# Optimization experiments

Measured on AMD Instinct MI355X. Metric: run time of the kernel, lower is better.

The kernel has to match this reference:

```python
import jax, jax.numpy as jnp
from jax import lax

D_MODEL = 1024
BATCH = 32
SEQ = 256
DEPTH = 4
DEC_BATCH = 4
DEC_SEQ = 4096
PAST_LEN = 256

GRID_W = 64
N_MIXERS = 3
D_INNER = D_MODEL
RMS_EPS = 1e-6
RWKV_HEAD = 64
RWKV_HEADS = D_INNER // RWKV_HEAD
DECAY_LORA = 64
ICL_LORA = 64
GN_EPS = 64e-5
HEAD_DIM = 64
N_HEADS = D_INNER // HEAD_DIM
KV_HEADS = 4
Q_PER_KV = N_HEADS // KV_HEADS
ROPE_FREQS = HEAD_DIM // 4
ROPE_BASE = 10000.0
Q_BLOCK = 128
ATTN_IN_COLS = (N_HEADS + 2 * KV_HEADS) * HEAD_DIM + D_INNER
CONV_W = 3
N_LAYERS_A = (DEPTH + 2) // 3
N_LAYERS_B = (DEPTH + 1) // 3
N_LAYERS_C = DEPTH // 3


def rmsnorm(x, w):
    x32 = x.astype(jnp.float32)
    y = x32 * lax.rsqrt(jnp.mean(x32 * x32, axis=-1, keepdims=True) + RMS_EPS)
    return (y * w.astype(jnp.float32)).astype(x.dtype)


def neighbours(x):
    z = jnp.zeros_like(x[:, :1])
    prev = jnp.concatenate([z, x[:, :-1]], axis=1)
    nxt = jnp.concatenate([x[:, 1:], z], axis=1)
    return prev, nxt


def axial_rope_tables(rows):
    row = jnp.repeat(jnp.arange(rows), GRID_W)
    col = jnp.tile(jnp.arange(GRID_W), rows)
    inv = ROPE_BASE ** (-jnp.arange(ROPE_FREQS, dtype=jnp.float32) / ROPE_FREQS)
    ang = jnp.stack([row, col], axis=-1).astype(jnp.float32)[:, :, None] * inv
    return jnp.cos(ang), jnp.sin(ang)


def rope2d(x, cos, sin):
    xa = x.astype(jnp.float32).reshape(x.shape[:-1] + (2, 2, ROPE_FREQS))
    x1, x2 = xa[..., 0, :], xa[..., 1, :]
    c, s = cos[:, None], sin[:, None]
    out = jnp.stack([x1 * c - x2 * s, x2 * c + x1 * s], axis=-2)
    return out.reshape(x.shape).astype(x.dtype)


def block_attention(q, k, v):
    b, s = q.shape[:2]
    nb = s // Q_BLOCK
    qb = q.reshape(b, nb, Q_BLOCK, KV_HEADS, Q_PER_KV, HEAD_DIM).swapaxes(0, 1)
    scale = HEAD_DIM ** -0.5

    def one_block(qi):
        sc = jnp.einsum('bqkgd,btkd->bkgqt', qi, k).astype(jnp.float32) * scale
        pr = jax.nn.softmax(sc, axis=-1).astype(v.dtype)
        return jnp.einsum('bkgqt,btkd->bqkgd', pr, v)

    o = lax.map(one_block, qb)
    return o.swapaxes(0, 1).reshape(b, s, N_HEADS * HEAD_DIM)


def bidir_delta_scan(r, w, k, v, kk, a, s0):
    def orient(t):
        return jnp.concatenate([t[:, :, :1], jnp.flip(t[:, :, 1:], axis=1)], axis=2)

    xs = tuple(jnp.moveaxis(orient(t), 1, 0) for t in (r, w, k, v, kk, a))

    def step(S, inp):
        r_t, w_t, k_t, v_t, kk_t, a_t = inp
        sa = jnp.einsum('bdhvk,bdhk->bdhv', S, -kk_t)
        S = (S * w_t[..., None, :] + sa[..., None] * (kk_t * a_t)[..., None, :]
             + v_t[..., None] * k_t[..., None, :])
        return S, jnp.einsum('bdhvk,bdhk->bdhv', S, r_t)

    s_final, ys = lax.scan(step, s0, xs)
    return orient(jnp.moveaxis(ys, 0, 1)), s_final


def rwkv_mixer(h, p, j, s0):
    b, s, _ = h.shape
    prev, nxt = neighbours(h)
    xx = 0.5 * (prev + nxt) - h
    xs = h[:, :, None, :] + xx[:, :, None, :] * p['rwkv_mu'][j]
    rkvg = jnp.einsum('bsmd,mde->bsme', xs[:, :, :4], p['rwkv_w_in'][j])
    r, k, v, g = rkvg[:, :, 0], rkvg[:, :, 1], rkvg[:, :, 2], rkvg[:, :, 3]
    xw, xa = xs[:, :, 4], xs[:, :, 5]
    lw = p['rwkv_decay0'][j] + jnp.einsum(
        'bszr,zre->bsze', jnp.tanh(jnp.einsum('bsd,zdr->bszr', xw, p['rwkv_decay1'][j])), p['rwkv_decay2'][j])
    decay = jnp.exp(-jnp.exp(-jax.nn.softplus(-lw.astype(jnp.float32)) - 0.5))
    icl = jax.nn.sigmoid((p['rwkv_icl0'][j] + jnp.einsum(
        'bszr,zre->bsze', jnp.einsum('bsd,zdr->bszr', xa, p['rwkv_icl1'][j]), p['rwkv_icl2'][j])).astype(jnp.float32))

    def heads(t):
        return t.reshape(t.shape[:-1] + (RWKV_HEADS, RWKV_HEAD)).astype(jnp.float32)

    kk = heads(k * p['rwkv_k_k'][j])
    kk = kk / jnp.maximum(jnp.sqrt(jnp.sum(kk * kk, axis=-1, keepdims=True)), 1e-12)
    k_dir = k[:, :, None].astype(jnp.float32) * (1.0 + (icl - 1.0) * p['rwkv_k_a'][j].astype(jnp.float32))
    r_h, v_h, k_h, w_h, a_h = heads(r), heads(v), heads(k_dir), heads(decay), heads(icl)

    def two(t):
        return jnp.broadcast_to(t[:, :, None], (b, s, 2) + t.shape[2:])

    y, s_final = bidir_delta_scan(two(r_h), w_h, k_h, two(v_h), two(kk), a_h, s0)
    y = y.sum(axis=2)
    mu = jnp.mean(y, axis=-1, keepdims=True)
    var = jnp.mean(jnp.square(y - mu), axis=-1, keepdims=True)
    y = ((y - mu) * lax.rsqrt(var + GN_EPS)).reshape(b, s, D_INNER)
    y = y * p['rwkv_gn_w'][j].astype(jnp.float32) + p['rwkv_gn_b'][j].astype(jnp.float32)
    bonus = (jnp.sum(r_h[:, :, None] * k_h * p['rwkv_r_k'][j].astype(jnp.float32), axis=-1, keepdims=True)
             * v_h[:, :, None]).sum(axis=2).reshape(b, s, D_INNER)
    out = ((y + bonus) * jax.nn.silu(g.astype(jnp.float32))).astype(h.dtype)
    return out @ p['rwkv_w_out'][j], s_final.astype(h.dtype)


def attn_qkvg(h, p, j):
    b, s, _ = h.shape
    nq, nk = N_HEADS * HEAD_DIM, KV_HEADS * HEAD_DIM
    proj = h @ p['attn_w_in'][j]
    q = rmsnorm(proj[..., :nq].reshape(b, s, N_HEADS, HEAD_DIM), p['attn_q_norm'][j])
    k = rmsnorm(proj[..., nq:nq + nk].reshape(b, s, KV_HEADS, HEAD_DIM), p['attn_k_norm'][j])
    v = proj[..., nq + nk:nq + 2 * nk].reshape(b, s, KV_HEADS, HEAD_DIM)
    g = proj[..., nq + 2 * nk:]
    return q, k, v, g


def attn_context(h, p, j):
    q, k, v, g = attn_qkvg(h, p, j)
    o = block_attention(q, k, v)
    return (o * jax.nn.silu(g)) @ p['attn_w_out'][j], (k, v)


def attn_latent(h, p, j, k_ctx, v_ctx, cos, sin):
    q, k, v, g = attn_qkvg(h, p, j)
    q, k = rope2d(q, cos, sin), rope2d(k, cos, sin)
    k_all = jnp.concatenate([k, k_ctx.astype(k.dtype)], axis=1)
    v_all = jnp.concatenate([v, v_ctx.astype(v.dtype)], axis=1)
    o = block_attention(q, k_all, v_all)
    return (o * jax.nn.silu(g)) @ p['attn_w_out'][j]


def conv_mixer(h, p, j):
    proj = h @ p['conv_w_in'][j]
    bg, cg, u, g = jnp.split(proj, 4, axis=-1)
    u = cg * u
    prev, nxt = neighbours(u)
    w = p['conv_w'][j]
    u = prev * w[0] + u * w[1] + nxt * w[2] + p['conv_b'][j]
    return (bg * u * jax.nn.silu(g)) @ p['conv_w_out'][j]


def sublayer(x, cond, p, i, mixer_fn):
    ada = jax.nn.silu(cond) @ p['w_ada'][i] + p['b_ada'][i]
    shift, scale, gate = jnp.split(ada[:, None, :], 3, axis=-1)
    h = rmsnorm(x, p['norm_pre'][i]) * (1.0 + scale) + shift
    m, extra = mixer_fn(h)
    return x + gate * rmsnorm(m, p['norm_post'][i]), extra


def setup_inputs(seed: int = 0) -> dict:
    key = jax.random.key(seed)
    ks = iter(jax.random.split(key, 64))
    D, E = D_MODEL, D_INNER

    def nrm(shape, scale):
        return jax.random.normal(next(ks), shape, jnp.float32) * scale

    def uni(shape):
        return jax.random.uniform(next(ks), shape, jnp.float32)

    return {
        'x_prompt': nrm((BATCH, SEQ, D), 1.0),
        'x_sample': nrm((DEC_BATCH, DEC_SEQ, D), 1.0),
        'state_rwkv': nrm((DEC_BATCH, N_LAYERS_A, 2, RWKV_HEADS, RWKV_HEAD, RWKV_HEAD), 0.3),
        'cache_k': nrm((DEC_BATCH, N_LAYERS_B, PAST_LEN, KV_HEADS, HEAD_DIM), 1.0),
        'cache_v': nrm((DEC_BATCH, N_LAYERS_B, PAST_LEN, KV_HEADS, HEAD_DIM), 1.0),
        'c': nrm((DEC_BATCH, D), 1.0),
        'c_ctx': nrm((D,), 1.0),
        'norm_pre': 1.0 + nrm((DEPTH, D), 0.02),
        'norm_post': 1.0 + nrm((DEPTH, D), 0.02),
        'w_ada': nrm((DEPTH, D, 3 * D), 0.5 * D ** -0.5),
        'b_ada': nrm((DEPTH, 3 * D), 0.02),
        'rwkv_mu': uni((N_LAYERS_A, 6, D)),
        'rwkv_w_in': nrm((N_LAYERS_A, 4, D, E), D ** -0.5),
        'rwkv_decay0': nrm((N_LAYERS_A, 2, E), 0.5),
        'rwkv_decay1': nrm((N_LAYERS_A, 2, D, DECAY_LORA), D ** -0.5),
        'rwkv_decay2': nrm((N_LAYERS_A, 2, DECAY_LORA, E), 0.3 * DECAY_LORA ** -0.5),
        'rwkv_icl0': nrm((N_LAYERS_A, 2, E), 0.5),
        'rwkv_icl1': nrm((N_LAYERS_A, 2, D, ICL_LORA), D ** -0.5),
        'rwkv_icl2': nrm((N_LAYERS_A, 2, ICL_LORA, E), 0.3 * ICL_LORA ** -0.5),
        'rwkv_k_k': 0.85 + nrm((N_LAYERS_A, E), 0.02),
        'rwkv_k_a': 1.0 + nrm((N_LAYERS_A, E), 0.02),
        'rwkv_r_k': nrm((N_LAYERS_A, RWKV_HEADS, RWKV_HEAD), 0.1),
        'rwkv_gn_w': 1.0 + nrm((N_LAYERS_A, E), 0.02),
        'rwkv_gn_b': nrm((N_LAYERS_A, E), 0.02),
        'rwkv_w_out': nrm((N_LAYERS_A, E, D), E ** -0.5),
        'attn_w_in': nrm((N_LAYERS_B, D, ATTN_IN_COLS), D ** -0.5),
        'attn_q_norm': 1.0 + nrm((N_LAYERS_B, HEAD_DIM), 0.02),
        'attn_k_norm': 1.0 + nrm((N_LAYERS_B, HEAD_DIM), 0.02),
        'attn_w_out': nrm((N_LAYERS_B, E, D), E ** -0.5),
        'conv_w_in': nrm((N_LAYERS_C, D, 4 * E), D ** -0.5),
        'conv_w': nrm((N_LAYERS_C, CONV_W, E), CONV_W ** -0.5),
        'conv_b': nrm((N_LAYERS_C, E), 0.02),
        'conv_w_out': nrm((N_LAYERS_C, E, D), E ** -0.5),
    }


def reference(x_prompt, x_sample, state_rwkv, cache_k, cache_v, c, c_ctx,
              norm_pre, norm_post, w_ada, b_ada,
              rwkv_mu, rwkv_w_in, rwkv_decay0, rwkv_decay1, rwkv_decay2,
              rwkv_icl0, rwkv_icl1, rwkv_icl2, rwkv_k_k, rwkv_k_a, rwkv_r_k,
              rwkv_gn_w, rwkv_gn_b, rwkv_w_out,
              attn_w_in, attn_q_norm, attn_k_norm, attn_w_out,
              conv_w_in, conv_w, conv_b, conv_w_out):
# ... rest of the reference not shown
```

## Files before the change

### kernel.hip

```cpp
#include <hip/hip_runtime.h>
#include <hip/hip_cooperative_groups.h>
#include <cstdio>
namespace cg = cooperative_groups;

typedef unsigned short bf16_t;
using bf16x8 = __attribute__((ext_vector_type(8))) short;
using f32x16 = __attribute__((ext_vector_type(16))) float;
using u32x4 = __attribute__((ext_vector_type(4))) unsigned;
using u32x2 = __attribute__((ext_vector_type(2))) unsigned;

#define NT 512
#ifndef REP_GEMM
#define REP_GEMM 1
#endif
#ifndef REP_SCAN
#define REP_SCAN 1
#endif
#ifndef REP_ATTN
#define REP_ATTN 1
#endif
#ifndef REP_SYNC
#define REP_SYNC 1
#endif
#define DI __device__ __forceinline__
// ... 342 lines not shown
      } else if (nt < 12) {
        const int kvh = (nt - 10) * 2 + hh;
        if (g == 0) {
          float* cv = p.out + OUT_CV + (size_t)t * 256 + kvh * 64;
#pragma unroll
          for (int q = 0; q < 16; ++q) *(float4*)(cv + 4 * q) = make_float4(x[4 * q], x[4 * q + 1], x[4 * q + 2], x[4 * q + 3]);
        }
        bf16_t* vt = slots + 4 * SLOT_ELEMS + SLOT_ELEMS / 2 + ((size_t)(b * 4 + kvh) * 64) * Ltot + s;
        { size_t vo = 0;
#pragma unroll
        for (int d = 0; d < 64; ++d) { vt[vo] = (bf16_t)f2bf(x[d]); vo += Ltot; asm volatile("" : "+v"(vo)); } }
      } else {
        bf16_t* dg = slots + 3 * SLOT_ELEMS + (size_t)t * 1024 + (nt - 12) * 128 + hh * 64;
#pragma unroll
        for (int q = 0; q < 8; ++q) { u32x4 o; o[0] = pack2(x[8 * q], x[8 * q + 1]); o[1] = pack2(x[8 * q + 2], x[8 * q + 3]); o[2] = pack2(x[8 * q + 4], x[8 * q + 5]); o[3] = pack2(x[8 * q + 6], x[8 * q + 7]); *(u32x4*)(dg + 8 * q) = o; }
      }
    }
    __syncthreads();
  }
}

DI u32x4 cat8(const u32x2 lo, const u32x2 hi) { u32x4 v; v[0] = lo[0]; v[1] = lo[1]; v[2] = hi[0]; v[3] = hi[1]; return v; }
DI void phase_scan(const P& p, int g, int jl, unsigned char* lds) {
  const int tid = otid(), lane = tid & 63, wave = tid >> 6, r = lane & 31, h = lane >> 5;
  const int L = g ? 4096 : 256, B = g ? 4 : 32, nsc = L >> 5;
  float* sR = (float*)lds; float* sW = sR + 2048; float* sKD = sW + 2048; float* sKK = sKD + 2048; float* sKKA = sKK + 2048;
  bf16_t* sHW = (bf16_t*)(lds + 40960); bf16_t* sHA = (bf16_t*)(lds + 45568);
  bf16_t* oAL = (bf16_t*)(lds + 50176); bf16_t* oRH = (bf16_t*)(lds + 54784); bf16_t* oBE = (bf16_t*)(lds + 59392); bf16_t* oGA = (bf16_t*)(lds + 64000);
  bf16_t* oBEt = (bf16_t*)(lds + 68608); bf16_t* oGAt = (bf16_t*)(lds + 73728); bf16_t* oUt = (bf16_t*)(lds + 78848); bf16_t* oZt = (bf16_t*)(lds + 83968);
  float* Bm = (float*)(lds + 89088); float* RHS = (float*)(lds + 93696); float* lamC = (float*)(lds + 101888); float* sP = (float*)(lds + 102144);
  unsigned char* frag = lds + 104192;
  const bf16_t* slots = (const bf16_t*)(p.ws + WS_SLOT);
  const bf16_t* Rg = slots + 1 * SLOT_ELEMS; const bf16_t* Kg = slots + 2 * SLOT_ELEMS; const bf16_t* Vg = slots + 3 * SLOT_ELEMS;
  const bf16_t* hid = (const bf16_t*)(p.ws + WS_HID);
  float* bon = (float*)(p.ws + WS_BON);
  const int ntasks = B * 32;
  for (int task = blockIdx.x; task < ntasks; task += gridDim.x) {
    const int z = task & 1, head = (task >> 1) & 15, b = task >> 5;
    bf16_t* Yg = (bf16_t*)(p.ws + WS_SLOT) + (z ? 0 : 5) * SLOT_ELEMS;
    const int mat = (wave >> 1) & 1, ntt = wave & 1;
    unsigned char* lfr = lds + 110336 + (wave & 3) * 4096;
    if (wave >= 4) {
      const float* W2 = (mat ? p.in[18] : p.in[15]) + (size_t)(jl * 2 + z) * 65536 + head * 64 + 32 * ntt + r;
#pragma unroll
      for (int kk = 0; kk < 4; ++kk) { u32x4 pk;
#pragma unroll
        for (int j = 0; j < 4; ++j) pk[j] = pack2(W2[(size_t)(16 * kk + 8 * h + 2 * j) * 1024], W2[(size_t)(16 * kk + 8 * h + 2 * j + 1) * 1024]);
        *(u32x4*)(lfr + (kk * 64 + lane) * 16) = pk; }
    }
    const float bias = (mat ? p.in[16] : p.in[13])[(jl * 2 + z) * 1024 + head * 64 + 32 * ntt + r];
    const float kkc = p.in[19][jl * 1024 + head * 64 + lane], kac = p.in[20][jl * 1024 + head * 64 + lane], rkc = p.in[21][jl * 1024 + head * 64 + lane];
    f32x16 st0, st1;
#pragma unroll
    for (int q = 0; q < 16; ++q) { st0[q] = 0.f; st1[q] = 0.f; }
    const size_t stbase = ((((size_t)(b * 2 + jl) * 2 + z) * 16 + head) * 64 + (32 * (wave & 1) + r)) * 64;
    if (g && wave < 2) {
#pragma unroll
      for (int gq = 0; gq < 4; ++gq) {
        const float4 s0 = *(const float4*)(p.in[2] + stbase + 8 * gq + 4 * h), s1 = *(const float4*)(p.in[2] + stbase + 32 + 8 * gq + 4 * h);
        st0[4 * gq] = s0.x; st0[4 * gq + 1] = s0.y; st0[4 * gq + 2] = s0.z; st0[4 * gq + 3] = s0.w;
        st1[4 * gq] = s1.x; st1[4 * gq + 1] = s1.y; st1[4 * gq + 2] = s1.z; st1[4 * gq + 3] = s1.w;
      }
    }
    u32x4 pre[5];
    const int ht = tid - 256;
#define SCAN_LOAD(sc_)                                                                                    \
    { const int ht2 = otid() - 256;                                                                       \
    _Pragma("unroll") for (int i = 0; i < 5; ++i) {                                                       \
      const int id = ht2 + 256 * i;                                                                       \
      const int arr = id >> 8, s = (id >> 3) & 31, cc = (id & 7) * 8;                                     \
      const int tl = z ? (L - 1 - ((sc_) * 32 + s)) : ((sc_) * 32 + s);                                   \
      const size_t tok = (size_t)b * L + tl;                                                              \
      if (arr < 3) pre[i] = *(const u32x4*)((arr == 0 ? Rg : (arr == 1 ? Kg : Vg)) + tok * 1024 + head * 64 + cc); \
      else pre[i] = *(const u32x4*)(hid + tok * 256 + (arr - 3) * 128 + z * 64 + cc);                     \
    } }
#define NQ(t_) ((((t_) + 3) / 4 + 1) / 2)
#define SOLVE_ROWS(T0, T1)                                                                                \
    _Pragma("unroll") for (int t = (T0); t < (T1); ++t) {                                                 \
      if (t + 2 < 32) {                                                                                   \
        n2rhs = RHo[(t + 2) * 64];                                                                        \
        _Pragma("unroll") for (int q = 0; q < NQ(t + 2); ++q) { const f4v q4 = *(const __attribute__((address_space(3))) f4v*)(Bmo + (t + 2) * 36 + 8 * q); nc8[q] = make_float4(q4[0], q4[1], q4[2], q4[3]); } \
      }                                                                                                   \
      float a0s = crhs * mh, a1s = 0.f;                                                                   \
      _Pragma("unroll") for (int q = 0; q < NQ(t); ++q) {                                                 \
        a0s -= cb[q].x * zv[4 * q]; a1s -= cb[q].y * zv[4 * q + 1]; a0s -= cb[q].z * zv[4 * q + 2]; a1s -= cb[q].w * zv[4 * q + 3]; } \
      float zt = xhalf_sum(a0s + a1s);                                                                    \
      asm volatile("" : "+v"(zt) :: "memory");                                                            \
      zv[4 * (t >> 3) + (t & 3)] = ((((t >> 2) & 1) == h)) ? zt : zv[4 * (t >> 3) + (t & 3)];             \
      crhs = nrhs; nrhs = n2rhs;                                                                          \
      _Pragma("unroll") for (int q = 0; q < 4; ++q) { cb[q] = nb8[q]; nb8[q] = nc8[q]; }                  \
    }
    typedef float f4v __attribute__((ext_vector_type(4)));
    if (wave >= 4) { SCAN_LOAD(0) }
    for (int sc = -1; sc < nsc; ++sc) {
      const bool st_on = sc >= 0, hl_on = sc + 1 < nsc;
      bf16_t* oUc = (bf16_t*)(lds + ((sc & 1) ? 126720 : 78848));
      bf16_t* oUn = (bf16_t*)(lds + ((sc & 1) ? 78848 : 126720));
      f32x16 y0;
      const int vloc = 32 * (wave & 1) + r;
      if (st_on) {
      {
        const int k = lane, tq = wave;
        float wq[4];
#pragma unroll
        for (int j = 0; j < 4; ++j) wq[j] = sW[(4 * tq + j) * 64 + k];
        sP[tq * 64 + k] = (wq[0] * wq[1]) * (wq[2] * wq[3]);
        __syncthreads();
        float lam = 1.f;
#pragma unroll
        for (int q = 0; q < 7; ++q) { const float pq = sP[q * 64 + k]; lam *= (q < tq) ? pq : 1.f; }
        u32x2 bt, gt; float nb[4], gg[4];
#pragma unroll
        for (int j = 0; j < 4; ++j) {
          const int t = 4 * tq + j;
          const float lamp = lam; lam = lamp * wq[j];
          const float inv = __builtin_amdgcn_rcpf(lam);
          const float al = lamp * sKK[t * 64 + k], be = sKKA[t * 64 + k] * inv, ga = sKD[t * 64 + k] * inv, rh = lam * sR[t * 64 + k];
          oAL[t * 72 + k] = (bf16_t)f2bf(al); oRH[t * 72 + k] = (bf16_t)f2bf(rh); oBE[t * 72 + k] = (bf16_t)f2bf(be); oGA[t * 72 + k] = (bf16_t)f2bf(ga);
          nb[j] = -be; gg[j] = ga;
        }
        bt[0] = pack2(nb[0], nb[1]); bt[1] = pack2(nb[2], nb[3]); gt[0] = pack2(gg[0], gg[1]); gt[1] = pack2(gg[2], gg[3]);
        *(u32x2*)(oBEt + k * 40 + 4 * tq) = bt; *(u32x2*)(oGAt + k * 40 + 4 * tq) = gt;
        if (tq == 7) lamC[k] = lam;
      }
      __syncthreads();
      {
      const int tid = otid(), lane = tid & 63, wave = tid >> 6, r = lane & 31, h = lane >> 5; (void)r; (void)h; (void)lane; (void)wave;
      if (wave < 4) {
        const bf16_t* As = (wave & 1) ? oGA : oBE; const bf16_t* Bs = (wave < 2) ? oAL : oRH;
        f32x16 x;
#pragma unroll
        for (int q = 0; q < 16; ++q) x[q] = 0.f;
#pragma unroll
        for (int s = 0; s < 4; ++s) { const bf16x8 a = *(const bf16x8*)(As + r * 72 + 16 * s + 8 * h); const bf16x8 bb = *(const bf16x8*)(Bs + r * 72 + 16 * s + 8 * h); x = MFMA32(a, bb, x); }
#pragma unroll
        for (int q = 0; q < 16; ++q) { const int i = (q & 3) + 8 * (q >> 2) + 4 * h; const bool keep = (wave < 2) ? (i < r) : (i <= r); x[q] = keep ? x[q] : 0.f; }
        if (wave == 0) {
#pragma unroll
          for (int gq = 0; gq < 4; ++gq) *(float4*)(Bm + r * 36 + 8 * gq + 4 * h) = make_float4(x[4 * gq], x[4 * gq + 1], x[4 * gq + 2], x[4 * gq + 3]);
        } else {
          const float sg = (wave == 2) ? -1.f : 1.f;
#pragma unroll
          for (int s = 0; s < 2; ++s) { u32x4 pk;
#pragma unroll
            for (int j = 0; j < 4; ++j) pk[j] = pack2(sg * x[8 * s + 2 * j], sg * x[8 * s + 2 * j + 1]);
            *(u32x4*)(frag + (((wave - 1) * 2 + s) * 64 + lane) * 16) = pk; }
        }
      }
      }
      __syncthreads();
      if (wave < 2) {
        f32x16 a0;
#pragma unroll
        for (int q = 0; q < 16; ++q) { a0[q] = 0.f; y0[q] = 0.f; }
#pragma unroll
        for (int kb = 0; kb < 2; ++kb)
#pragma unroll
          for (int s = 0; s < 2; ++s) {
            u32x4 pk;
#pragma unroll
            for (int j = 0; j < 4; ++j) pk[j] = kb ? pack2(st1[8 * s + 2 * j], st1[8 * s + 2 * j + 1]) : pack2(st0[8 * s + 2 * j], st0[8 * s + 2 * j + 1]);
            const bf16x8 sf = __builtin_bit_cast(bf16x8, pk);
            const int ko = 32 * kb + 16 * s + 4 * h;
            const u32x4 aa = cat8(*(const u32x2*)(oAL + r * 72 + ko), *(const u32x2*)(oAL + r * 72 + ko + 8));
            const u32x4 ar = cat8(*(const u32x2*)(oRH + r * 72 + ko), *(const u32x2*)(oRH + r * 72 + ko + 8));
            a0 = MFMA32(__builtin_bit_cast(bf16x8, aa), sf, a0);
            y0 = MFMA32(__builtin_bit_cast(bf16x8, ar), sf, y0);
          }
#pragma unroll
        for (int s = 0; s < 2; ++s) {
          const bf16x8 fg = *(const bf16x8*)(frag + ((0 * 2 + s) * 64 + lane) * 16);
          const bf16x8 fpg = *(const bf16x8*)(frag + ((2 * 2 + s) * 64 + lane) * 16);
          const u32x4 ub = cat8(*(const u32x2*)(oUc + vloc * 40 + 16 * s + 4 * h), *(const u32x2*)(oUc + vloc * 40 + 16 * s + 4 * h + 8));
          a0 = MFMA32(fg, __builtin_bit_cast(bf16x8, ub), a0);
          y0 = MFMA32(fpg, __builtin_bit_cast(bf16x8, ub), y0);
        }
#pragma unroll
        for (int q = 0; q < 16; ++q) RHS[((q & 3) + 8 * (q >> 2) + 4 * h) * 64 + vloc] = a0[q];
        float* park = (float*)(lds + 131840) + wave * 3072 + lane * 4;
#pragma unroll
        for (int gq = 0; gq < 4; ++gq) {
          *(float4*)(park + gq * 256) = make_float4(st0[4 * gq], st0[4 * gq + 1], st0[4 * gq + 2], st0[4 * gq + 3]);
          *(float4*)(park + 1024 + gq * 256) = make_float4(st1[4 * gq], st1[4 * gq + 1], st1[4 * gq + 2], st1[4 * gq + 3]);
          *(float4*)(park + 2048 + gq * 256) = make_float4(y0[4 * gq], y0[4 * gq + 1], y0[4 * gq + 2], y0[4 * gq + 3]);
        }
      }
      }
      float zv[16]; float4 cb[4], nb8[4], nc8[4]; float crhs = 0.f, nrhs = 0.f, n2rhs = 0.f;
      const float mh = h ? 0.f : 1.f;
#pragma unroll
      for (int t = 0; t < 16; ++t) zv[t] = 0.f;
#pragma unroll
      for (int q = 0; q < 4; ++q) { cb[q] = make_float4(0.f, 0.f, 0.f, 0.f); nb8[q] = make_float4(0.f, 0.f, 0.f, 0.f); nc8[q] = make_float4(0.f, 0.f, 0.f, 0.f); }
      const __attribute__((address_space(3))) float* Bmo = (const __attribute__((address_space(3))) float*)(unsigned)(unsigned long long)(Bm + 4 * h);
      const __attribute__((address_space(3))) float* RHo = (const __attribute__((address_space(3))) float*)(unsigned)(unsigned long long)(RHS + vloc);
      asm volatile("" : "+v"(Bmo), "+v"(RHo));
      if (wave < 2 && st_on) { crhs = RHo[0]; nrhs = RHo[64]; const f4v q4 = *(const __attribute__((address_space(3))) f4v*)(Bmo + 36); nb8[0] = make_float4(q4[0], q4[1], q4[2], q4[3]); }
      if (wave < 2) { if (st_on) { SOLVE_ROWS(0, 6) } }
      else if (wave >= 4 && hl_on) {
#pragma unroll
        for (int i = 0; i < 5; ++i) {
          const int id = ht + 256 * i; const int arr = id >> 8, s = (id >> 3) & 31, cc = (id & 7) * 8;
          const u32x4 u = pre[i];
          if (arr < 2) { float* d = (arr == 0 ? sR : sKD) + s * 64 + cc;
            *(float4*)d = make_float4(bflo(u[0]), bfhi(u[0]), bflo(u[1]), bfhi(u[1])); *(float4*)(d + 4) = make_float4(bflo(u[2]), bfhi(u[2]), bflo(u[3]), bfhi(u[3])); }
          else if (arr == 2) {
#pragma unroll
            for (int j = 0; j < 4; ++j) { oUn[(cc + 2 * j) * 40 + s] = (bf16_t)(u[j] & 0xffffu); oUn[(cc + 2 * j + 1) * 40 + s] = (bf16_t)(u[j] >> 16); }
          } else *(u32x4*)((arr == 3 ? sHW : sHA) + s * 72 + cc) = u;
        }
        if (sc + 2 < nsc) { SCAN_LOAD(sc + 2) }
      }
      __syncthreads();
      if (wave < 2) { if (st_on) { SOLVE_ROWS(6, 24) } }
      else if (wave >= 4 && hl_on) {
        f32x16 acc;
#pragma unroll
        for (int i = 0; i < 16; ++i) acc[i] = 0.f;
        const bf16_t* sH = mat ? sHA : sHW;
#pragma unroll
        for (int kk = 0; kk < 4; ++kk) { const bf16x8 a = *(const bf16x8*)(sH + r * 72 + 16 * kk + 8 * h); const bf16x8 bw = *(const bf16x8*)(lfr + (kk * 64 + lane) * 16); acc = MFMA32(a, bw, acc); }
#pragma unroll
        for (int i = 0; i < 16; ++i) {
          const int srow = (i & 3) + 8 * (i >> 2) + 4 * h, c = 32 * ntt + r;
          const float xv = acc[i] + bias;
          const float sg = __builtin_amdgcn_rcpf(1.f + __expf(-xv));
          if (mat == 0) sW[srow * 64 + c] = __expf(-0.60653065971263342f * sg);
          else sKKA[srow * 64 + c] = sg;
        }
      }
      __syncthreads();
      if (wave < 2) { if (st_on) {
        SOLVE_ROWS(24, 32)
#pragma unroll
        for (int q = 0; q < 4; ++q) { u32x2 o; o[0] = pack2(zv[4 * q], zv[4 * q + 1]); o[1] = pack2(zv[4 * q + 2], zv[4 * q + 3]);
          *(u32x2*)(oZt + vloc * 40 + 4 * (2 * q + h)) = o; }
        } }
      else if (wave >= 4 && hl_on) {
#pragma unroll
        for (int i = 0; i < 8; ++i) {
          const int s = (wave - 4) + 4 * i; const int c = lane;
          const float kraw = sKD[s * 64 + c], a = sKKA[s * 64 + c], rr = sR[s * 64 + c];
          const float pk = kraw * kkc; const float ss = wave_sum(pk * pk);
          const float kk = pk * rsqrtf(fmaxf(ss, 1e-24f));
          const float kd = kraw * (1.f + (a - 1.f) * kac);
          const float bs = wave_sum(rr * kd * rkc);
          sKD[s * 64 + c] = kd; sKK[s * 64 + c] = kk; sKKA[s * 64 + c] = kk * a;
          if (c == 0) { const int tl = z ? (L - 1 - ((sc + 1) * 32 + s)) : ((sc + 1) * 32 + s); bon[(((size_t)b * L + tl) * 16 + head) * 2 + z] = bs; }
        }
      }
      __syncthreads();
      if (st_on) {
      {
      const int tid = otid(), lane = tid & 63, wave = tid >> 6, r = lane & 31, h = lane >> 5; (void)r; (void)h; (void)lane; (void)wave;
      if (wave < 2) {
        { const float* park = (const float*)(lds + 131840) + wave * 3072 + lane * 4;
#pragma unroll
          for (int gq = 0; gq < 4; ++gq) {
            const float4 a = *(const float4*)(park + gq * 256), bq = *(const float4*)(park + 1024 + gq * 256), cq = *(const float4*)(park + 2048 + gq * 256);
            st0[4 * gq] = a.x; st0[4 * gq + 1] = a.y; st0[4 * gq + 2] = a.z; st0[4 * gq + 3] = a.w;
            st1[4 * gq] = bq.x; st1[4 * gq + 1] = bq.y; st1[4 * gq + 2] = bq.z; st1[4 * gq + 3] = bq.w;
            y0[4 * gq] = cq.x; y0[4 * gq + 1] = cq.y; y0[4 * gq + 2] = cq.z; y0[4 * gq + 3] = cq.w;
          } }
#pragma unroll
        for (int s = 0; s < 2; ++s) {
          const bf16x8 ub = *(const bf16x8*)(oUc + vloc * 40 + 16 * s + 8 * h), zb = *(const bf16x8*)(oZt + vloc * 40 + 16 * s + 8 * h);
          const bf16x8 g0 = *(const bf16x8*)(oGAt + r * 40 + 16 * s + 8 * h), g1 = *(const bf16x8*)(oGAt + (32 + r) * 40 + 16 * s + 8 * h);
          const bf16x8 b0 = *(const bf16x8*)(oBEt + r * 40 + 16 * s + 8 * h), b1 = *(const bf16x8*)(oBEt + (32 + r) * 40 + 16 * s + 8 * h);
          st0 = MFMA32(g0, ub, st0); st0 = MFMA32(b0, zb, st0);
          st1 = MFMA32(g1, ub, st1); st1 = MFMA32(b1, zb, st1);
          const bf16x8 fpb = *(const bf16x8*)(frag + ((1 * 2 + s) * 64 + lane) * 16);
          const u32x4 z8 = cat8(*(const u32x2*)(oZt + vloc * 40 + 16 * s + 4 * h), *(const u32x2*)(oZt + vloc * 40 + 16 * s + 4 * h + 8));
          y0 = MFMA32(fpb, __builtin_bit_cast(bf16x8, z8), y0);
        }
#pragma unroll
        for (int gq = 0; gq < 4; ++gq) {
          const float4 l0 = *(const float4*)(lamC + 8 * gq + 4 * h), l1 = *(const float4*)(lamC + 32 + 8 * gq + 4 * h);
          st0[4 * gq] *= l0.x; st0[4 * gq + 1] *= l0.y; st0[4 * gq + 2] *= l0.z; st0[4 * gq + 3] *= l0.w;
          st1[4 * gq] *= l1.x; st1[4 * gq + 1] *= l1.y; st1[4 * gq + 2] *= l1.z; st1[4 * gq + 3] *= l1.w;
        }
#pragma unroll
        for (int q = 0; q < 16; ++q) {
          const int t = (q & 3) + 8 * (q >> 2) + 4 * h; const int tl = z ? (L - 1 - (sc * 32 + t)) : (sc * 32 + t);
          Yg[((size_t)b * L + tl) * 1024 + head * 64 + vloc] = (bf16_t)f2bf(y0[q]);
        }
      }
      }
      __syncthreads();
      }
    }
#undef SOLVE_ROWS
#undef SCAN_LOAD
    if (g == 0 && wave < 2) {
#pragma unroll
      for (int gq = 0; gq < 4; ++gq) {
        *(float4*)(p.out + OUT_ST + stbase + 8 * gq + 4 * h) = make_float4(st0[4 * gq], st0[4 * gq + 1], st0[4 * gq + 2], st0[4 * gq + 3]);
        *(float4*)(p.out + OUT_ST + stbase + 32 + 8 * gq + 4 * h) = make_float4(st1[4 * gq], st1[4 * gq + 1], st1[4 * gq + 2], st1[4 * gq + 3]);
      }
    }
    __syncthreads();
  }
}

DI void phase_rwkv_combine(const P& p, int g, int jl) {
  const int T = g ? 16384 : 8192;
  const int tid = otid(); const int lane = tid & 63, wave = tid >> 6;
  bf16_t* slots = (bf16_t*)(p.ws + WS_SLOT);
  const float* bon = (const float*)(p.ws + WS_BON);
  for (int t = blockIdx.x * 8 + wave; t < T; t += gridDim.x * 8) {
    const size_t o = (size_t)t * 1024 + 16 * lane; const int head = lane >> 2;
    float y[16], v[16], gg[16];
#pragma unroll
    for (int q = 0; q < 2; ++q) {
      const u32x4 a = *(const u32x4*)(slots + 5 * SLOT_ELEMS + o + 8 * q), bq = *(const u32x4*)(slots + 0 * SLOT_ELEMS + o + 8 * q);
      const u32x4 vq = *(const u32x4*)(slots + 3 * SLOT_ELEMS + o + 8 * q), gq = *(const u32x4*)(slots + 4 * SLOT_ELEMS + o + 8 * q);
#pragma unroll
      for (int i = 0; i < 4; ++i) { y[8 * q + 2 * i] = bflo(a[i]) + bflo(bq[i]); y[8 * q + 2 * i + 1] = bfhi(a[i]) + bfhi(bq[i]);
        v[8 * q + 2 * i] = bflo(vq[i]); v[8 * q + 2 * i + 1] = bfhi(vq[i]); gg[8 * q + 2 * i] = bflo(gq[i]); gg[8 * q + 2 * i + 1] = bfhi(gq[i]); }
    }
    float s = 0.f;
#pragma unroll
    for (int i = 0; i < 16; ++i) s += y[i];
    const float mean = quad_sum(s) * (1.f / 64.f);
    float vs = 0.f;
#pragma unroll
    for (int i = 0; i < 16; ++i) { const float d = y[i] - mean; vs += d * d; }
    const float rstd = rsqrtf(quad_sum(vs) * (1.f / 64.f) + 64e-5f);
    const float bs = bon[((size_t)t * 16 + head) * 2] + bon[((size_t)t * 16 + head) * 2 + 1];
    const float* gw = p.in[22] + jl * 1024 + 16 * lane; const float* gb = p.in[23] + jl * 1024 + 16 * lane;
    float ov[16];
#pragma unroll
    for (int i = 0; i < 16; ++i) ov[i] = ((y[i] - mean) * rstd * gw[i] + gb[i] + bs * v[i]) * silu(gg[i]);
#pragma unroll
    for (int q = 0; q < 2; ++q) { u32x4 w; w[0] = pack2(ov[8 * q], ov[8 * q + 1]); w[1] = pack2(ov[8 * q + 2], ov[8 * q + 3]); w[2] = pack2(ov[8 * q + 4], ov[8 * q + 5]); w[3] = pack2(ov[8 * q + 6], ov[8 * q + 7]);
      *(u32x4*)(slots + 4 * SLOT_ELEMS + o + 8 * q) = w; }
  }
}

DI void phase_conv(const P& p, int g) {
  const int T = g ? 16384 : 8192, Lmask = g ? 4095 : 255;
  bf16_t* slots = (bf16_t*)(p.ws + WS_SLOT);
  const bf16_t* BG = slots + 2 * SLOT_ELEMS; const bf16_t* CG = slots + 3 * SLOT_ELEMS; const bf16_t* U = slots + 4 * SLOT_ELEMS; const bf16_t* G = slots + 5 * SLOT_ELEMS;
  bf16_t* O = slots;
  for (int e = blockIdx.x * NT + otid(); e < T * 128; e += gridDim.x * NT) {
    const int t = e >> 7, c = (e & 127) * 8; const size_t o = (size_t)t * 1024 + c; const int tl = t & Lmask;
    const u32x4 zz = {0u, 0u, 0u, 0u};
    const u32x4 c1 = *(const u32x4*)(CG + o), u1 = *(const u32x4*)(U + o);
    const u32x4 c0 = tl != 0 ? *(const u32x4*)(CG + o - 1024) : zz, u0 = tl != 0 ? *(const u32x4*)(U + o - 1024) : zz;
    const u32x4 c2 = tl != Lmask ? *(const u32x4*)(CG + o + 1024) : zz, u2 = tl != Lmask ? *(const u32x4*)(U + o + 1024) : zz;
    const u32x4 bg = *(const u32x4*)(BG + o), gg = *(const u32x4*)(G + o);
    const float* cw = p.in[30]; const float* cb = p.in[31];
    u32x4 w;
#pragma unroll
    for (int i = 0; i < 4; ++i) {
      const int ch = c + 2 * i;
      const float lo = bflo(bg[i]) * (cw[ch] * bflo(c0[i]) * bflo(u0[i]) + cw[1024 + ch] * bflo(c1[i]) * bflo(u1[i]) + cw[2048 + ch] * bflo(c2[i]) * bflo(u2[i]) + cb[ch]) * silu(bflo(gg[i]));
      const float hi = bfhi(bg[i]) * (cw[ch + 1] * bfhi(c0[i]) * bfhi(u0[i]) + cw[1024 + ch + 1] * bfhi(c1[i]) * bfhi(u1[i]) + cw[2048 + ch + 1] * bfhi(c2[i]) * bfhi(u2[i]) + cb[ch + 1]) * silu(bfhi(gg[i]));
      w[i] = pack2(lo, hi);
    }
    *(u32x4*)(O + o) = w;
  }
}

DI void phase_attn(const P& p, int g, unsigned char* lds) {
  const int tid = otid(), lane = tid & 63, wave = tid >> 6, r = lane & 31, h = lane >> 5;
  const int L = g ? 4096 : 256, Ltot = g ? 4352 : 256, B = g ? 4 : 32;
  const int nq = L >> 6, ntasks = B * 4 * nq, nkt = Ltot >> 6;
  bf16_t* slots = (bf16_t*)(p.ws + WS_SLOT);
  bf16_t* Q = slots + 2 * SLOT_ELEMS; const bf16_t* G = slots + 3 * SLOT_ELEMS;
  const bf16_t* Kb = slots + 4 * SLOT_ELEMS; const bf16_t* Vt = Kb + SLOT_ELEMS / 2;
  const float SC = 0.125f * 1.4426950408889634f;
  for (int task = blockIdx.x; task < ntasks; task += gridDim.x) {
    const int qt = task % nq, kvh = (task / nq) & 3, b = task / (nq * 4);
    const int head = kvh * 4 + (wave >> 1); const int q0 = qt * 64 + (wave & 1) * 32;
    const size_t tok = (size_t)b * L + q0 + r;
    bf16x8 qf[4];
#pragma unroll
    for (int ds = 0; ds < 4; ++ds) qf[ds] = *(const bf16x8*)(Q + tok * 1024 + head * 64 + ds * 16 + h * 8);
    float m = -1e30f, lsum = 0.f;
    f32x16 O0, O1;
#pragma unroll
    for (int i = 0; i < 16; ++i) { O0[i] = 0.f; O1[i] = 0.f; }
    const int lrow = tid >> 3, lc = (tid & 7) * 8;
    const bf16_t* gK = Kb + ((size_t)b * Ltot + lrow) * 256 + kvh * 64 + lc;
    const bf16_t* gV = Vt + ((size_t)(b * 4 + kvh) * 64 + lrow) * Ltot + lc;
    u32x4 rk = *(const u32x4*)gK, rv = *(const u32x4*)gV;
    *(u32x4*)(lds + lrow * 144 + lc * 2) = rk; *(u32x4*)(lds + 9216 + lrow * 144 + lc * 2) = rv;
    __syncthreads();
    for (int kt = 0; kt < nkt; ++kt) {
      const unsigned char* cur = lds + (kt & 1) * 18432; unsigned char* nxt = lds + ((kt + 1) & 1) * 18432;
      if (kt + 1 < nkt) { rk = *(const u32x4*)(gK + (size_t)(kt + 1) * 64 * 256); rv = *(const u32x4*)(gV + (kt + 1) * 64); }
      f32x16 s0, s1;
#pragma unroll
      for (int i = 0; i < 16; ++i) { s0[i] = 0.f; s1[i] = 0.f; }
#pragma unroll
      for (int ds = 0; ds < 4; ++ds) {
        const bf16x8 a0 = *(const bf16x8*)(cur + r * 144 + (ds * 16 + h * 8) * 2);
        const bf16x8 a1 = *(const bf16x8*)(cur + (32 + r) * 144 + (ds * 16 + h * 8) * 2);
        s0 = MFMA32(a0, qf[ds], s0); s1 = MFMA32(a1, qf[ds], s1);
      }
      float tmax = s0[0];
#pragma unroll
      for (int i = 1; i < 16; ++i) tmax = fmaxf(tmax, s0[i]);
#pragma unroll
      for (int i = 0; i < 16; ++i) tmax = fmaxf(tmax, s1[i]);
      tmax = xhalf_max(tmax);
      const float mnew = fmaxf(m, tmax * SC);
      const float alpha = __builtin_amdgcn_exp2f(m - mnew);
      float ps = 0.f;
#pragma unroll
      for (int i = 0; i < 16; ++i) { s0[i] = __builtin_amdgcn_exp2f(s0[i] * SC - mnew); s1[i] = __builtin_amdgcn_exp2f(s1[i] * SC - mnew); ps += s0[i] + s1[i]; }
      lsum = lsum * alpha + ps; m = mnew;
#pragma unroll
      for (int i = 0; i < 16; ++i) { O0[i] *= alpha; O1[i] *= alpha; }
      const unsigned char* vs = cur + 9216;
#pragma unroll
      for (int kb = 0; kb < 2; ++kb)
#pragma unroll
        for (int s = 0; s < 2; ++s) {
          u32x4 pk;
#pragma unroll
          for (int j = 0; j < 4; ++j) pk[j] = kb ? pack2(s1[8 * s + 2 * j], s1[8 * s + 2 * j + 1]) : pack2(s0[8 * s + 2 * j], s0[8 * s + 2 * j + 1]);
          const bf16x8 pf = __builtin_bit_cast(bf16x8, pk);
          const int ko = (32 * kb + 16 * s + 4 * h) * 2;
          { const u32x2 lo = *(const u32x2*)(vs + r * 144 + ko), hi = *(const u32x2*)(vs + r * 144 + ko + 16);
            u32x4 av; av[0] = lo[0]; av[1] = lo[1]; av[2] = hi[0]; av[3] = hi[1];
            O0 = MFMA32(__builtin_bit_cast(bf16x8, av), pf, O0); }
          { const u32x2 lo = *(const u32x2*)(vs + (32 + r) * 144 + ko), hi = *(const u32x2*)(vs + (32 + r) * 144 + ko + 16);
            u32x4 av; av[0] = lo[0]; av[1] = lo[1]; av[2] = hi[0]; av[3] = hi[1];
            O1 = MFMA32(__builtin_bit_cast(bf16x8, av), pf, O1); }
        }
      if (kt + 1 < nkt) { *(u32x4*)(nxt + lrow * 144 + lc * 2) = rk; *(u32x4*)(nxt + 9216 + lrow * 144 + lc * 2) = rv; }
// ... 160 lines not shown
```

Baseline: 4.818 ms.

## Offload RWKV scan output computation from state waves to idle waves 2-3

```diff
diff --git a/kernel.hip b/kernel.hip
--- a/kernel.hip
+++ b/kernel.hip
@@ -518,7 +518,7 @@
       if (wave < 2) {
         f32x16 a0;
 #pragma unroll
-        for (int q = 0; q < 16; ++q) { a0[q] = 0.f; y0[q] = 0.f; }
+        for (int q = 0; q < 16; ++q) a0[q] = 0.f;
 #pragma unroll
         for (int kb = 0; kb < 2; ++kb)
 #pragma unroll
@@ -529,17 +529,13 @@
             const bf16x8 sf = __builtin_bit_cast(bf16x8, pk);
             const int ko = 32 * kb + 16 * s + 4 * h;
             const u32x4 aa = cat8(*(const u32x2*)(oAL + r * 72 + ko), *(const u32x2*)(oAL + r * 72 + ko + 8));
-            const u32x4 ar = cat8(*(const u32x2*)(oRH + r * 72 + ko), *(const u32x2*)(oRH + r * 72 + ko + 8));
             a0 = MFMA32(__builtin_bit_cast(bf16x8, aa), sf, a0);
-            y0 = MFMA32(__builtin_bit_cast(bf16x8, ar), sf, y0);
           }
 #pragma unroll
         for (int s = 0; s < 2; ++s) {
           const bf16x8 fg = *(const bf16x8*)(frag + ((0 * 2 + s) * 64 + lane) * 16);
-          const bf16x8 fpg = *(const bf16x8*)(frag + ((2 * 2 + s) * 64 + lane) * 16);
           const u32x4 ub = cat8(*(const u32x2*)(oUc + vloc * 40 + 16 * s + 4 * h), *(const u32x2*)(oUc + vloc * 40 + 16 * s + 4 * h + 8));
           a0 = MFMA32(fg, __builtin_bit_cast(bf16x8, ub), a0);
-          y0 = MFMA32(fpg, __builtin_bit_cast(bf16x8, ub), y0);
         }
 #pragma unroll
         for (int q = 0; q < 16; ++q) RHS[((q & 3) + 8 * (q >> 2) + 4 * h) * 64 + vloc] = a0[q];
@@ -548,7 +544,6 @@
         for (int gq = 0; gq < 4; ++gq) {
           *(float4*)(park + gq * 256) = make_float4(st0[4 * gq], st0[4 * gq + 1], st0[4 * gq + 2], st0[4 * gq + 3]);
           *(float4*)(park + 1024 + gq * 256) = make_float4(st1[4 * gq], st1[4 * gq + 1], st1[4 * gq + 2], st1[4 * gq + 3]);
-          *(float4*)(park + 2048 + gq * 256) = make_float4(y0[4 * gq], y0[4 * gq + 1], y0[4 * gq + 2], y0[4 * gq + 3]);
         }
       }
       }
@@ -579,6 +574,34 @@
       }
       __syncthreads();
       if (wave < 2) { if (st_on) { SOLVE_ROWS(6, 24) } }
+      else if (wave < 4) { if (st_on) {
+        const float* park = (const float*)(lds + 131840) + (wave - 2) * 3072 + lane * 4;
+#pragma unroll
+        for (int gq = 0; gq < 4; ++gq) {
+          const float4 a = *(const float4*)(park + gq * 256), bq = *(const float4*)(park + 1024 + gq * 256);
+          st0[4 * gq] = a.x; st0[4 * gq + 1] = a.y; st0[4 * gq + 2] = a.z; st0[4 * gq + 3] = a.w;
+          st1[4 * gq] = bq.x; st1[4 * gq + 1] = bq.y; st1[4 * gq + 2] = bq.z; st1[4 * gq + 3] = bq.w;
+        }
+#pragma unroll
+        for (int q = 0; q < 16; ++q) y0[q] = 0.f;
+#pragma unroll
+        for (int kb = 0; kb < 2; ++kb)
+#pragma unroll
+          for (int s = 0; s < 2; ++s) {
+            u32x4 pk;
+#pragma unroll
+            for (int j = 0; j < 4; ++j) pk[j] = kb ? pack2(st1[8 * s + 2 * j], st1[8 * s + 2 * j + 1]) : pack2(st0[8 * s + 2 * j], st0[8 * s + 2 * j + 1]);
+            const int ko = 32 * kb + 16 * s + 4 * h;
+            const u32x4 ar = cat8(*(const u32x2*)(oRH + r * 72 + ko), *(const u32x2*)(oRH + r * 72 + ko + 8));
+            y0 = MFMA32(__builtin_bit_cast(bf16x8, ar), __builtin_bit_cast(bf16x8, pk), y0);
+          }
+#pragma unroll
+        for (int s = 0; s < 2; ++s) {
+          const bf16x8 fpg = *(const bf16x8*)(frag + ((2 * 2 + s) * 64 + lane) * 16);
+          const u32x4 ub = cat8(*(const u32x2*)(oUc + vloc * 40 + 16 * s + 4 * h), *(const u32x2*)(oUc + vloc * 40 + 16 * s + 4 * h + 8));
+          y0 = MFMA32(fpg, __builtin_bit_cast(bf16x8, ub), y0);
+        }
+      } }
       else if (wave >= 4 && hl_on) {
         f32x16 acc;
 #pragma unroll
@@ -623,10 +646,9 @@
         { const float* park = (const float*)(lds + 131840) + wave * 3072 + lane * 4;
 #pragma unroll
           for (int gq = 0; gq < 4; ++gq) {
-            const float4 a = *(const float4*)(park + gq * 256), bq = *(const float4*)(park + 1024 + gq * 256), cq = *(const float4*)(park + 2048 + gq * 256);
+            const float4 a = *(const float4*)(park + gq * 256), bq = *(const float4*)(park + 1024 + gq * 256);
             st0[4 * gq] = a.x; st0[4 * gq + 1] = a.y; st0[4 * gq + 2] = a.z; st0[4 * gq + 3] = a.w;
             st1[4 * gq] = bq.x; st1[4 * gq + 1] = bq.y; st1[4 * gq + 2] = bq.z; st1[4 * gq + 3] = bq.w;
-            y0[4 * gq] = cq.x; y0[4 * gq + 1] = cq.y; y0[4 * gq + 2] = cq.z; y0[4 * gq + 3] = cq.w;
           } }
 #pragma unroll
         for (int s = 0; s < 2; ++s) {
@@ -635,15 +657,19 @@
           const bf16x8 b0 = *(const bf16x8*)(oBEt + r * 40 + 16 * s + 8 * h), b1 = *(const bf16x8*)(oBEt + (32 + r) * 40 + 16 * s + 8 * h);
           st0 = MFMA32(g0, ub, st0); st0 = MFMA32(b0, zb, st0);
           st1 = MFMA32(g1, ub, st1); st1 = MFMA32(b1, zb, st1);
-          const bf16x8 fpb = *(const bf16x8*)(frag + ((1 * 2 + s) * 64 + lane) * 16);
-          const u32x4 z8 = cat8(*(const u32x2*)(oZt + vloc * 40 + 16 * s + 4 * h), *(const u32x2*)(oZt + vloc * 40 + 16 * s + 4 * h + 8));
-          y0 = MFMA32(fpb, __builtin_bit_cast(bf16x8, z8), y0);
         }
 #pragma unroll
         for (int gq = 0; gq < 4; ++gq) {
           const float4 l0 = *(const float4*)(lamC + 8 * gq + 4 * h), l1 = *(const float4*)(lamC + 32 + 8 * gq + 4 * h);
           st0[4 * gq] *= l0.x; st0[4 * gq + 1] *= l0.y; st0[4 * gq + 2] *= l0.z; st0[4 * gq + 3] *= l0.w;
           st1[4 * gq] *= l1.x; st1[4 * gq + 1] *= l1.y; st1[4 * gq + 2] *= l1.z; st1[4 * gq + 3] *= l1.w;
+        }
+      } else if (wave < 4) {
+#pragma unroll
+        for (int s = 0; s < 2; ++s) {
+          const bf16x8 fpb = *(const bf16x8*)(frag + ((1 * 2 + s) * 64 + lane) * 16);
+          const u32x4 z8 = cat8(*(const u32x2*)(oZt + vloc * 40 + 16 * s + 4 * h), *(const u32x2*)(oZt + vloc * 40 + 16 * s + 4 * h + 8));
+          y0 = MFMA32(fpb, __builtin_bit_cast(bf16x8, z8), y0);
         }
 #pragma unroll
         for (int q = 0; q < 16; ++q) {
```

Result: no change. 4.729 ms (-1.9%).
